# Kernel tuning notes

Measured on AMD Instinct MI355X. Metric: run time of the kernel, lower is better.

The kernel has to match this reference:

```python
import jax, jax.numpy as jnp
from jax import lax
import numpy as np

D_MODEL = 1024
BATCH = 2
SEQ = 16384
DEPTH = 4

EPS = 1e-6
NEG_INF = -1e30
FORCE = 1e4
HEAD_DIM = 64
D_MIX = D_MODEL
GDN_HEADS = D_MIX // 4 // HEAD_DIM
GDN_WIDTH = GDN_HEADS * HEAD_DIM
GDN_CONV = 4
GDN_CHUNK = 64
NSA_HEADS = D_MIX // 2 // HEAD_DIM
NSA_WIDTH = NSA_HEADS * HEAD_DIM
NSA_KV_HEADS = 2
NSA_GROUP = NSA_HEADS // NSA_KV_HEADS
NSA_KV_WIDTH = NSA_KV_HEADS * HEAD_DIM
CMP_STRIDE = 16
CMP_LEN = 2 * CMP_STRIDE
SLC_BLOCK = 64
N_SELECT = 16
WINDOW = 512
Q_BLOCK = 128
CONV_WIDTH = D_MIX - GDN_WIDTH - NSA_WIDTH
CONV_K = 3
ROPE_THETA = 500000.0
ROT_DIM = HEAD_DIM // 4
D_FF = ((8 * D_MODEL + 3 * 256 - 1) // (3 * 256)) * 256
IN_SIZES = (GDN_WIDTH, GDN_WIDTH, GDN_WIDTH, GDN_WIDTH, GDN_HEADS, GDN_HEADS,
            NSA_WIDTH, NSA_KV_WIDTH, NSA_KV_WIDTH, NSA_KV_WIDTH, NSA_KV_WIDTH, NSA_KV_WIDTH, NSA_KV_WIDTH,
            3 * NSA_HEADS, CONV_WIDTH, CONV_WIDTH, CONV_WIDTH)
D_IN = sum(IN_SIZES)


def rms_norm(x, gain):
    xf = x.astype(jnp.float32)
    y = xf * lax.rsqrt(jnp.mean(xf * xf, axis=-1, keepdims=True) + EPS)
    return (y * gain.astype(jnp.float32)).astype(x.dtype)


def l2_norm(x):
    return x * lax.rsqrt(jnp.sum(x * x, axis=-1, keepdims=True) + EPS)


def causal_depthwise_conv(x, w):
    k = w.shape[0]
    return lax.conv_general_dilated(x, w[:, None, :].astype(x.dtype), window_strides=(1,),
                                    padding=[(k - 1, 0)], dimension_numbers=("NWC", "WIO", "NWC"),
                                    feature_group_count=x.shape[-1])


def rope_tables(positions):
    inv = jnp.float32(ROPE_THETA) ** (-jnp.arange(0, ROT_DIM, 2, dtype=jnp.float32) / ROT_DIM)
    ang = positions.astype(jnp.float32)[..., None] * inv
    return jnp.cos(ang), jnp.sin(ang)


def apply_partial_rope(x, cos, sin):
    extra = x.ndim - 3
    shp = cos.shape[:2] + (1,) * extra + cos.shape[-1:]
    c, s = cos.reshape(shp), sin.reshape(shp)
    half = ROT_DIM // 2
    x1 = x[..., :half].astype(jnp.float32)
    x2 = x[..., half:ROT_DIM].astype(jnp.float32)
    rot = jnp.concatenate([x1 * c - x2 * s, x2 * c + x1 * s], axis=-1).astype(x.dtype)
    return jnp.concatenate([rot, x[..., ROT_DIM:]], axis=-1)


def masked_softmax(scores, mask):
    s = jnp.where(mask, scores.astype(jnp.float32), NEG_INF)
    return jnp.where(mask, jax.nn.softmax(s, axis=-1), 0.0)


def gated_delta_rule(q, k, v, g, beta):
    b, T, h, dk = q.shape
    dv = v.shape[-1]
    n = T // GDN_CHUNK
    q = l2_norm(q.astype(jnp.float32)) * (dk ** -0.5)
    k = l2_norm(k.astype(jnp.float32))
    v = v.astype(jnp.float32)

    def chunks(t):
        return t.reshape(b, n, GDN_CHUNK, h, t.shape[-1]).transpose(0, 3, 1, 2, 4)

    qc, kc, vc = chunks(q), chunks(k), chunks(v)
    gc = g.astype(jnp.float32).reshape(b, n, GDN_CHUNK, h).transpose(0, 3, 1, 2)
    bc = beta.astype(jnp.float32).reshape(b, n, GDN_CHUNK, h).transpose(0, 3, 1, 2)
    gcum = jnp.cumsum(gc, axis=-1)
    tril = jnp.tril(jnp.ones((GDN_CHUNK, GDN_CHUNK), dtype=bool))
    strict = jnp.tril(jnp.ones((GDN_CHUNK, GDN_CHUNK), dtype=bool), -1)
    diff = gcum[..., :, None] - gcum[..., None, :]
    decay = jnp.where(tril, jnp.exp(jnp.where(tril, diff, 0.0)), 0.0)
    kb = kc * bc[..., None]
    a = jnp.where(strict, jnp.einsum("bhncd,bhnsd->bhncs", kb, kc) * decay, 0.0)
    ia = a + jnp.eye(GDN_CHUNK, dtype=jnp.float32)
    rhs = jnp.concatenate([vc * bc[..., None], kb * jnp.exp(gcum)[..., None]], axis=-1)
    sol = lax.linalg.triangular_solve(ia, rhs, left_side=True, lower=True, unit_diagonal=True)
    u, w = sol[..., :dv], sol[..., dv:]
    qk = jnp.where(tril, jnp.einsum("bhncd,bhnsd->bhncs", qc, kc) * decay, 0.0)
    q_dec = qc * jnp.exp(gcum)[..., None]
    k_dec = kc * jnp.exp(gcum[..., -1:] - gcum)[..., None]
    g_last = jnp.exp(gcum[..., -1])

    def step(state, xs):
        u_i, w_i, qd_i, kd_i, qk_i, gl_i = xs
        v_new = u_i - w_i @ state
        o_i = qd_i @ state + qk_i @ v_new
        state = state * gl_i[..., None, None] + jnp.einsum("bhck,bhcv->bhkv", kd_i, v_new)
        return state, o_i

    xs = tuple(jnp.moveaxis(t, 2, 0) for t in (u, w, q_dec, k_dec, qk, g_last))
    s0 = jnp.zeros((b, h, dk, dv), jnp.float32)
    _, o = lax.scan(step, s0, xs)
    return o.transpose(1, 0, 3, 2, 4).reshape(b, T, h, dv)


def compress_blocks(t, pe, w1, w2):
    b, T, g, d = t.shape
    nb = T // CMP_STRIDE
    blk = t.reshape(b, nb, CMP_STRIDE, g, d)
    win = jnp.concatenate([blk[:, :-1], blk[:, 1:]], axis=2) + pe[:, None, :].astype(t.dtype)
    flat = win.transpose(0, 1, 3, 2, 4).reshape(b, nb - 1, g, CMP_LEN * d)
    return jax.nn.gelu(flat @ w1) @ w2


def nsa_attention(q, k_cmp, v_cmp, k_slc, v_slc, k_win, v_win, gate_logits, cos, sin,
                  q_gain, k_gain, cmp_pe, cmp_w1, cmp_w2):
    b, T = q.shape[:2]
    G, R, dh = NSA_KV_HEADS, NSA_GROUP, HEAD_DIM
    kv = lambda t: t.reshape(b, T, G, dh)
    qn = rms_norm(q.reshape(b, T, G, R, dh), q_gain)
    qr = apply_partial_rope(qn, cos, sin)
    kc = rms_norm(compress_blocks(kv(k_cmp), cmp_pe[0], cmp_w1[0], cmp_w2[0]), k_gain[0])
    vc = compress_blocks(kv(v_cmp), cmp_pe[1], cmp_w1[1], cmp_w2[1])
    ks = apply_partial_rope(rms_norm(kv(k_slc), k_gain[1]), cos, sin)
    kw = apply_partial_rope(rms_norm(kv(k_win), k_gain[2]), cos, sin)
    nslc = T // SLC_BLOCK
    n_sel = min(N_SELECT, nslc)
    ks_blk = ks.reshape(b, nslc, SLC_BLOCK, G, dh).transpose(0, 3, 1, 2, 4)
    vs_blk = kv(v_slc).reshape(b, nslc, SLC_BLOCK, G, dh).transpose(0, 3, 1, 2, 4)
    pad = ((0, 0), (WINDOW, 0), (0, 0), (0, 0))
    kw_pad, vw_pad = jnp.pad(kw, pad), jnp.pad(kv(v_win), pad)
    gates = jax.nn.sigmoid(gate_logits.astype(jnp.float32)).reshape(b, T, G, R, 3)
    nc = kc.shape[1]
    cmp_end = jnp.arange(nc) * CMP_STRIDE + CMP_LEN - 1
    ratio = SLC_BLOCK // CMP_STRIDE
    frac = jnp.minimum(CMP_LEN, SLC_BLOCK - CMP_STRIDE * jnp.arange(ratio)).astype(jnp.float32) / CMP_LEN
    scale = dh ** -0.5
    b_ix = jnp.arange(b)[:, None, None, None]
    g_ix = jnp.arange(G)[None, :, None, None]

    def block(i):
        s = i * Q_BLOCK
        tq = s + jnp.arange(Q_BLOCK)
        q_n = lax.dynamic_slice_in_dim(qn, s, Q_BLOCK, 1)
        q_r = lax.dynamic_slice_in_dim(qr, s, Q_BLOCK, 1)
        gt = lax.dynamic_slice_in_dim(gates, s, Q_BLOCK, 1)
        cmask = cmp_end[None, :] <= tq[:, None]
        p_c = masked_softmax(jnp.einsum("bqgrd,bcgd->bgrqc", q_n, kc) * scale, cmask)
        o_c = jnp.einsum("bgrqc,bcgd->bqgrd", p_c.astype(vc.dtype), vc)
        imp = jnp.pad(p_c.sum(axis=2), ((0, 0), (0, 0), (0, 0), (0, 1))).reshape(b, G, Q_BLOCK, nslc, ratio)
        own, spill = imp @ frac, imp @ (1.0 - frac)
        slc = own + jnp.pad(spill[..., :-1], ((0, 0), (0, 0), (0, 0), (1, 0)))
        cur = (tq // SLC_BLOCK)[:, None]
        j = jnp.arange(nslc)[None, :]
        forced = (j == 0) | (j == cur) | (j == cur - 1)
        score = jnp.where(forced, FORCE, jnp.where(j <= cur, slc, -FORCE))
        _, idx = lax.top_k(score, n_sel)
        k_g = ks_blk[b_ix, g_ix, idx].reshape(b, G, Q_BLOCK, n_sel * SLC_BLOCK, dh)
        v_g = vs_blk[b_ix, g_ix, idx].reshape(b, G, Q_BLOCK, n_sel * SLC_BLOCK, dh)
        kpos = (idx[..., None] * SLC_BLOCK + jnp.arange(SLC_BLOCK)).reshape(b, G, Q_BLOCK, -1)
        smask = (kpos <= tq[:, None])[:, :, None]
        p_s = masked_softmax(jnp.einsum("bqgrd,bgqkd->bgrqk", q_r, k_g) * scale, smask)
        o_s = jnp.einsum("bgrqk,bgqkd->bqgrd", p_s.astype(v_g.dtype), v_g)
        kb = lax.dynamic_slice_in_dim(kw_pad, s, Q_BLOCK + WINDOW, 1)
        vb = lax.dynamic_slice_in_dim(vw_pad, s, Q_BLOCK + WINDOW, 1)
        kpos_w = s - WINDOW + jnp.arange(Q_BLOCK + WINDOW)
        dist = tq[:, None] - kpos_w[None, :]
        wmask = (dist >= 0) & (dist < WINDOW) & (kpos_w >= 0)[None, :]
        p_w = masked_softmax(jnp.einsum("bqgrd,bkgd->bgrqk", q_r, kb) * scale, wmask)
        o_w = jnp.einsum("bgrqk,bkgd->bqgrd", p_w.astype(vb.dtype), vb)
        return (gt[..., 0:1] * o_c + gt[..., 1:2] * o_s + gt[..., 2:3] * o_w).astype(q.dtype)

    out = lax.map(block, jnp.arange(T // Q_BLOCK))
    return out.transpose(1, 0, 2, 3, 4, 5).reshape(b, T, NSA_WIDTH)


def setup_inputs(seed: int = 0) -> dict:
    key = jax.random.key(seed)
    ks = jax.random.split(key, 20)
    f32 = jnp.float32
    nrm = lambda k, shp, sc: jax.random.normal(k, shp, f32) * sc
    gain = lambda k, shp: 1.0 + 0.02 * jax.random.normal(k, shp, f32)
    dt = jnp.exp(jax.random.uniform(ks[5], (DEPTH, GDN_HEADS), f32) * (jnp.log(0.1) - jnp.log(0.001)) + jnp.log(0.001))
    return {
        "x": nrm(ks[0], (BATCH, SEQ, D_MODEL), 1.0),
        "positions": jnp.tile(jnp.arange(SEQ, dtype=jnp.int32)[None, :], (BATCH, 1)),
        "attn_norm": gain(ks[1], (DEPTH, D_MODEL)),
        "w_in": nrm(ks[2], (DEPTH, D_MODEL, D_IN), D_MODEL ** -0.5),
        "gdn_conv_w": nrm(ks[3], (DEPTH, GDN_CONV, 3 * GDN_WIDTH), GDN_CONV ** -0.5),
        "gdn_a_log": jnp.log(jax.random.uniform(ks[4], (DEPTH, GDN_HEADS), f32, 1.0, 16.0)),
        "gdn_dt_bias": dt + jnp.log(-jnp.expm1(-dt)),
        "gdn_norm": gain(ks[6], (DEPTH, HEAD_DIM)),
        "nsa_q_norm": gain(ks[7], (DEPTH, HEAD_DIM)),
        "nsa_k_norm": gain(ks[8], (DEPTH, 3, HEAD_DIM)),
        "nsa_cmp_pe": nrm(ks[9], (DEPTH, 2, CMP_LEN, HEAD_DIM), 0.1),
        "nsa_cmp_w1": nrm(ks[10], (DEPTH, 2, CMP_LEN * HEAD_DIM, HEAD_DIM), (CMP_LEN * HEAD_DIM) ** -0.5),
        "nsa_cmp_w2": nrm(ks[11], (DEPTH, 2, HEAD_DIM, HEAD_DIM), HEAD_DIM ** -0.5),
        "conv_w": nrm(ks[12], (DEPTH, CONV_K, CONV_WIDTH), CONV_K ** -0.5),
        "w_out": nrm(ks[13], (DEPTH, D_MIX, D_MODEL), D_MIX ** -0.5),
        "ffn_norm": gain(ks[14], (DEPTH, D_MODEL)),
        "w_gate_up": nrm(ks[15], (DEPTH, D_MODEL, 2 * D_FF), D_MODEL ** -0.5),
        "w_down": nrm(ks[16], (DEPTH, D_FF, D_MODEL), D_FF ** -0.5),
    }


def reference(x, positions, attn_norm, w_in, gdn_conv_w, gdn_a_log, gdn_dt_bias, gdn_norm,
# ... rest of the reference not shown
```

## Files before the change

### kernel.hip

```cpp
#include <hip/hip_runtime.h>
#include <hip/hip_cooperative_groups.h>
#include <cstdio>
#include <cstring>
namespace cg = cooperative_groups;

#ifndef ZTEST
#define ZTEST 0
#endif
typedef unsigned short u16;
typedef unsigned int u32;
typedef __attribute__((ext_vector_type(8))) short bf16x8;
typedef __attribute__((ext_vector_type(4))) short bf16x4;
typedef __attribute__((ext_vector_type(4))) float f32x4;

constexpr int NB = 2, T = 16384, NTOK = NB * T, DM = 1024, DFF = 2816, DEPTH = 4;
constexpr int PJ = 3072;
constexpr int C_GQ = 0, C_GK = 256, C_GV = 512, C_GZ = 768, C_NQ = 1024, C_KCMP = 1536, C_VCMP = 1664,
              C_KSLC = 1792, C_VSLC = 1920, C_KWIN = 2048, C_VWIN = 2176, C_CB = 2304, C_CC = 2560, C_CX = 2816;
constexpr size_t MiB = 1ull << 20;
constexpr size_t OFF_H = 0, OFF_PROJ = 64 * MiB, OFF_SMALL = 256 * MiB, OFF_W = 260 * MiB, OFF_GDN = 288 * MiB,
                 OFF_OG = 384 * MiB, OFF_OC = 416 * MiB, OFF_VT = 480 * MiB, OFF_KC = 496 * MiB, OFF_SEL = 497 * MiB,
                 OFF_ROPE = 499 * MiB, OFF_GL = 501 * MiB, OFF_CNT = 501 * MiB + 65536;
constexpr size_t W_IN = 0, W_OUT = 6553600, W_GU = 8650752, W_DOWN = 20185088, W_C1 = 25952256, W_C2 = 26476544;
constexpr int CHUNK_B = 49152;
constexpr float SC2 = 0.125f * 1.4426950408889634f;

struct Params {
  const float* x_in; const int* positions; const float* attn_norm; const float* w_in; const float* gdn_conv_w;
  const float* gdn_a_log; const float* gdn_dt_bias; const float* gdn_norm; const float* nsa_q_norm;
  const float* nsa_k_norm; const float* cmp_pe; const float* cmp_w1; const float* cmp_w2; const float* conv_w;
  const float* w_out; const float* ffn_norm; const float* w_gate_up; const float* w_down;
  float* out; char* ws;
};


__device__ __forceinline__ int otid() { int t = threadIdx.x; asm volatile("" : "+v"(t)); return t; }
__device__ __forceinline__ int obid() { int t = blockIdx.x; asm volatile("" : "+s"(t)); return t; }
typedef const __attribute__((address_space(4))) Params* KP;
__device__ __forceinline__ KP kargs() {
  KP k = (KP)__builtin_amdgcn_kernarg_segment_ptr();
  asm volatile("" : "+s"(k));
  return k;
}

typedef __bf16 bf2_t __attribute__((ext_vector_type(2)));
typedef float f2_t __attribute__((ext_vector_type(2)));
__device__ __forceinline__ u32 pack2(float a, float b) {
  f2_t v = {a, b};
  bf2_t r = __builtin_convertvector(v, bf2_t);
  return __builtin_bit_cast(u32, r);
}
__device__ __forceinline__ u16 f2bf(float f) { return (u16)(pack2(f, 0.f) & 0xffffu); }
__device__ __forceinline__ float bf2f(u16 h) { return __uint_as_float(((u32)h) << 16); }
__device__ __forceinline__ float wave_sum(float v) {
#pragma unroll
  for (int o = 32; o; o >>= 1) v += __shfl_xor(v, o);
  return v;
}
__device__ __forceinline__ float sigmoidf_(float x) { return 1.f / (1.f + __expf(-x)); }
__device__ __forceinline__ f32x4 mfma16(bf16x8 a, bf16x8 b, f32x4 c) {
  return __builtin_amdgcn_mfma_f32_16x16x32_bf16(a, b, c, 0, 0, 0);
}
__device__ __forceinline__ bf16x8 pack8(f32x4 a, f32x4 b) {
  union { bf16x8 v; u32 u[4]; } r;
  r.u[0] = pack2(a[0], a[1]); r.u[1] = pack2(a[2], a[3]);
  r.u[2] = pack2(b[0], b[1]); r.u[3] = pack2(b[2], b[3]);
  return r.v;
}

__device__ __forceinline__ void rmsnorm_rows(const float* __restrict__ x, const float* __restrict__ gain, u16* __restrict__ h) {
  int lane = otid() & 63;
  int gw = obid() * 4 + (otid() >> 6), nw = gridDim.x * 4;
  for (int row = gw; row < NTOK; row += nw) {
    const float4* xr = (const float4*)(x + (size_t)row * DM);
    float4 v[4];
    float ss = 0.f;
#pragma unroll
    for (int i = 0; i < 4; ++i) {
      v[i] = xr[lane + 64 * i];
      ss += v[i].x * v[i].x + v[i].y * v[i].y + v[i].z * v[i].z + v[i].w * v[i].w;
    }
    ss = wave_sum(ss);
    float rs = rsqrtf(ss * (1.f / DM) + 1e-6f);
#pragma unroll
    for (int i = 0; i < 4; ++i) {
      float4 g = ((const float4*)gain)[lane + 64 * i];
      uint2 o;
      o.x = pack2(v[i].x * rs * g.x, v[i].y * rs * g.y);
      o.y = pack2(v[i].z * rs * g.z, v[i].w * rs * g.w);
      *(uint2*)(h + (size_t)row * DM + (lane + 64 * i) * 4) = o;
    }
  }
}

struct MapId { __device__ int operator()(int n) const { return n; } };
struct MapIn {
  __device__ int operator()(int n) const {
    if (n < 1024) return n;
    if (n < 2304) return n + 8;
    if (n < 3072) return n + 32;
    if (n < 3080) return n - 3072 + 1024;
    if (n < 3104) return n - 3080 + 2312;
    return -1;
  }
};
struct MapGU {
  __device__ int operator()(int n) const {
    int grp = n >> 6, r = n & 63;
    return r < 32 ? grp * 32 + r : DFF + grp * 32 + (r - 32);
  }
};
template <class Map>
__device__ __forceinline__ void transpose_tile(const float* __restrict__ src, int lds_, Map map, u16* __restrict__ dst, int ldd, int n0,
                               int k0, float* t) {
  int tid = otid();
#pragma unroll 4
  for (int i = 0; i < 16; ++i) {
    int k = i * 4 + (tid >> 6), n = tid & 63;
    int sn = map(n0 + n);
    t[k * 65 + n] = sn >= 0 ? src[(size_t)(k0 + k) * lds_ + sn] : 0.f;
  }
  __syncthreads();
#pragma unroll 4
  for (int i = 0; i < 16; ++i) {
    int n = i * 4 + (tid >> 6), k = tid & 63;
    dst[(size_t)(n0 + n) * ldd + k0 + k] = f2bf(t[k * 65 + n]);
  }
  __syncthreads();
}

__device__ __forceinline__ void convert_weights(KP p, int l, char* smem) {
  float* t = (float*)smem;
  char* W = p->ws + OFF_W;
  const int J0 = 800, J1 = J0 + 256, J2 = J1 + 1408, J3 = J2 + 704, J4 = J3 + 64, J5 = J4 + 2;
  for (int job = obid(); job < J5; job += gridDim.x) {
    if (job < J0) {
      transpose_tile(p->w_in + (size_t)l * DM * 3104, 3104, MapIn(), (u16*)(W + W_IN), 1024, (job >> 4) * 64,
                     (job & 15) * 64, t);
    } else if (job < J1) {
      int j = job - J0;
      transpose_tile(p->w_out + (size_t)l * DM * DM, 1024, MapId(), (u16*)(W + W_OUT), 1024, (j >> 4) * 64,
                     (j & 15) * 64, t);
    } else if (job < J2) {
      int j = job - J1;
      transpose_tile(p->w_gate_up + (size_t)l * DM * 2 * DFF, 2 * DFF, MapGU(), (u16*)(W + W_GU), 1024, (j >> 4) * 64,
                     (j & 15) * 64, t);
    } else if (job < J3) {
      int j = job - J2;
      transpose_tile(p->w_down + (size_t)l * DFF * DM, 1024, MapId(), (u16*)(W + W_DOWN), DFF, (j / 44) * 64,
                     (j % 44) * 64, t);
    } else if (job < J4) {
      int j = job - J3;
      int which = j >> 5, kt = j & 31;
      transpose_tile(p->cmp_w1 + (size_t)(l * 2 + which) * 2048 * 64, 64, MapId(),
                     (u16*)(W + W_C1) + (size_t)which * 64 * 2048, 2048, 0, kt * 64, t);
    } else {
      int which = job - J4;
      transpose_tile(p->cmp_w2 + (size_t)(l * 2 + which) * 64 * 64, 64, MapId(), (u16*)(W + W_C2) + which * 4096, 64, 0,
                     0, t);
    }
  }
}

#define WAIT_VM(n) asm volatile("s_waitcnt vmcnt(" #n ")" ::: "memory")
#define RAW_BAR() do { asm volatile("s_waitcnt lgkmcnt(0)" ::: "memory"); __builtin_amdgcn_s_barrier(); } while (0)
typedef __attribute__((ext_vector_type(16))) float f32x16;
template <class Epi>
__device__ __forceinline__ void gemm_phase(const u16* __restrict__ A, int lda, const u16* __restrict__ Bt, int ldb, int K, int ntm,
                           int ntn, char* smem, Epi epi) {
  const int tid = otid(), lane = tid & 63, wv = tid >> 6;
  const int wm = wv >> 1, wn = wv & 1, l31 = lane & 31, hi = lane >> 5;
  const int ntiles = ntm * ntn, nk = K >> 5;
  const int lrow = tid >> 2, lc = tid & 3;
  const int woff = lrow * 64 + ((lc ^ ((lrow >> 2) & 3)) * 16);
  const int sw = (l31 >> 2) & 3;
  const int arow = (wm * 128 + l31) * 64, brow = 16384 + (wn * 64 + l31) * 64;
#define TILE_DECODE(id_, row0_, col0_, tn_)                                                  \
  do {                                                                                       \
    int xcd_ = (id_) & 7, loc_ = (id_) >> 3;                                                 \
    int per_rb_ = 8 * ntn;                                                                   \
    int rb_ = loc_ / per_rb_, rem_ = loc_ % per_rb_;                                         \
    int cb_ = rem_ >> 6, rem2_ = rem_ & 63;                                                  \
    int width_ = (cb_ + 1) * 8 <= ntn ? 8 : ntn - cb_ * 8;                                   \
    int tm_l_ = rb_ * 8 + rem2_ / width_;                                                    \
    tn_ = cb_ * 8 + rem2_ % width_;                                                          \
    row0_ = (tm_l_ * 8 + xcd_) * 256;                                                        \
    col0_ = tn_ * 128;                                                                       \
  } while (0)
#define G_LOAD(R, kt_)                                                       \
  do {                                                                       \
    R##a0 = *(const uint4*)(gA + (kt_) * 32);                                \
    R##a1 = *(const uint4*)(gA + a64 + (kt_) * 32);                          \
    R##a2 = *(const uint4*)(gA + 2 * a64 + (kt_) * 32);                      \
    R##a3 = *(const uint4*)(gA + 3 * a64 + (kt_) * 32);                      \
    R##b0 = *(const uint4*)(gB + (kt_) * 32);                                \
    R##b1 = *(const uint4*)(gB + b64 + (kt_) * 32);                          \
  } while (0)
#define G_WRITE(R, slot_)                                                    \
  do {                                                                       \
    char* st_ = smem + (slot_) * 24576 + woff;                               \
    *(uint4*)(st_) = R##a0;                                                  \
    *(uint4*)(st_ + 4096) = R##a1;                                           \
    *(uint4*)(st_ + 8192) = R##a2;                                           \
    *(uint4*)(st_ + 12288) = R##a3;                                          \
    *(uint4*)(st_ + 16384) = R##b0;                                          \
    *(uint4*)(st_ + 20480) = R##b1;                                          \
  } while (0)
#define G_KSTEP(st_, ks_)                                                                        \
  do {                                                                                           \
    const int po_ = (((ks_) * 2 + hi) ^ sw) * 16;                                                \
    bf16x8 b0_ = *(const bf16x8*)(st_ + brow + po_), b1_ = *(const bf16x8*)(st_ + brow + 2048 + po_); \
    bf16x8 a0_ = *(const bf16x8*)(st_ + arow + po_), a1_ = *(const bf16x8*)(st_ + arow + 2048 + po_); \
    bf16x8 a2_ = *(const bf16x8*)(st_ + arow + 4096 + po_), a3_ = *(const bf16x8*)(st_ + arow + 6144 + po_); \
    acc[0][0] = __builtin_amdgcn_mfma_f32_32x32x16_bf16(b0_, a0_, acc[0][0], 0, 0, 0);           \
    acc[0][1] = __builtin_amdgcn_mfma_f32_32x32x16_bf16(b1_, a0_, acc[0][1], 0, 0, 0);           \
    acc[1][0] = __builtin_amdgcn_mfma_f32_32x32x16_bf16(b0_, a1_, acc[1][0], 0, 0, 0);           \
    acc[1][1] = __builtin_amdgcn_mfma_f32_32x32x16_bf16(b1_, a1_, acc[1][1], 0, 0, 0);           \
    acc[2][0] = __builtin_amdgcn_mfma_f32_32x32x16_bf16(b0_, a2_, acc[2][0], 0, 0, 0);           \
    acc[2][1] = __builtin_amdgcn_mfma_f32_32x32x16_bf16(b1_, a2_, acc[2][1], 0, 0, 0);           \
    acc[3][0] = __builtin_amdgcn_mfma_f32_32x32x16_bf16(b0_, a3_, acc[3][0], 0, 0, 0);           \
    acc[3][1] = __builtin_amdgcn_mfma_f32_32x32x16_bf16(b1_, a3_, acc[3][1], 0, 0, 0);           \
  } while (0)
#define G_COMPUTE(slot_)                                   \
  do {                                                     \
    const char* st_ = smem + (slot_) * 24576;              \
    __builtin_amdgcn_s_setprio(1);                         \
    G_KSTEP(st_, 0); G_KSTEP(st_, 1);                      \
    __builtin_amdgcn_s_setprio(0);                         \
  } while (0)
#define G_ITER(u_, RN, sn_)                                                   \
  if (kt + (u_) < nk) {                                                       \
    const int k_ = kt + (u_);                                                 \
    if (k_ + 1 < nk) G_WRITE(RN, sn_);                                        \
    if (k_ + 3 < nk) G_LOAD(RN, k_ + 3);                                      \
    G_COMPUTE(u_);                                                            \
    RAW_BAR();                                                                \
  }
  const size_t a64 = (size_t)64 * lda, b64 = (size_t)64 * ldb;
  int id = obid();
  int row0 = 0, col0 = 0, tn = 0;
  const u16 *gA = A, *gB = Bt;
  uint4 R0a0, R0a1, R0a2, R0a3, R0b0, R0b1, R1a0, R1a1, R1a2, R1a3, R1b0, R1b1;
  if (id < ntiles) {
    TILE_DECODE(id, row0, col0, tn);
    gA = A + (size_t)(row0 + lrow) * lda + lc * 8;
    gB = Bt + (size_t)(col0 + lrow) * ldb + lc * 8;
    G_LOAD(R0, 0);
    G_LOAD(R1, 1);
  }
  while (id < ntiles) {
    f32x16 acc[4][2];
#pragma unroll
    for (int m = 0; m < 4; ++m)
#pragma unroll
      for (int n = 0; n < 2; ++n)
#pragma unroll
        for (int r = 0; r < 16; ++r) acc[m][n][r] = 0.f;
    G_WRITE(R0, 0);
    G_LOAD(R0, 2);
    RAW_BAR();
    for (int kt = 0; kt < nk; kt += 2) {
      G_ITER(0, R1, 1)
      G_ITER(1, R0, 0)
    }
    const int erow = row0 + wm * 128 + l31, ecol = col0 + wn * 64 + hi * 4, etn = tn;
    id += gridDim.x;
    if (id < ntiles) {
      TILE_DECODE(id, row0, col0, tn);
      gA = A + (size_t)(row0 + lrow) * lda + lc * 8;
      gB = Bt + (size_t)(col0 + lrow) * ldb + lc * 8;
      G_LOAD(R0, 0);
      G_LOAD(R1, 1);
    }
    epi(acc, erow, ecol, etn);
  }
}

struct EpiInProj {
  u16* proj; float* small_;
  __device__ __forceinline__ void operator()(f32x16 (&acc)[4][2], int rbase, int cbase, int tn) const {
    if (tn < 24) {
#pragma unroll
      for (int m = 0; m < 4; ++m)
#pragma unroll
        for (int n = 0; n < 2; ++n)
#pragma unroll
          for (int g = 0; g < 4; ++g) {
            uint2 o;
            o.x = pack2(acc[m][n][g * 4 + 0], acc[m][n][g * 4 + 1]);
            o.y = pack2(acc[m][n][g * 4 + 2], acc[m][n][g * 4 + 3]);
            *(uint2*)(proj + (size_t)(rbase + m * 32) * PJ + cbase + n * 32 + g * 8) = o;
          }
    } else {
#pragma unroll
      for (int m = 0; m < 4; ++m)
#pragma unroll
        for (int g = 0; g < 4; ++g) {
          int c = cbase + g * 8 - 3072;
          if (c < 32)
            *(float4*)(small_ + (size_t)(rbase + m * 32) * 32 + c) =
                make_float4(acc[m][0][g * 4 + 0], acc[m][0][g * 4 + 1], acc[m][0][g * 4 + 2], acc[m][0][g * 4 + 3]);
        }
    }
  }
};
struct EpiResid {
  const float* xin; float* xout;
  __device__ __forceinline__ void operator()(f32x16 (&acc)[4][2], int rbase, int cbase, int tn) const {
#pragma unroll
    for (int m = 0; m < 4; ++m)
#pragma unroll
      for (int n = 0; n < 2; ++n)
#pragma unroll
        for (int g = 0; g < 4; ++g) {
          size_t idx = (size_t)(rbase + m * 32) * DM + cbase + n * 32 + g * 8;
          float4 x = *(const float4*)(xin + idx);
          x.x += acc[m][n][g * 4 + 0]; x.y += acc[m][n][g * 4 + 1]; x.z += acc[m][n][g * 4 + 2]; x.w += acc[m][n][g * 4 + 3];
          *(float4*)(xout + idx) = x;
        }
  }
};
struct EpiSwiGLU {
  u16* act;
  __device__ __forceinline__ void operator()(f32x16 (&acc)[4][2], int rbase, int cbase, int tn) const {
    int grp = cbase >> 6, c4 = cbase & 7;
#pragma unroll
    for (int m = 0; m < 4; ++m)
#pragma unroll
      for (int g = 0; g < 4; ++g) {
        float v[4];
#pragma unroll
        for (int r = 0; r < 4; ++r) {
          float gt = acc[m][0][g * 4 + r], up = acc[m][1][g * 4 + r];
          v[r] = gt / (1.f + __expf(-gt)) * up;
        }
        uint2 o;
        o.x = pack2(v[0], v[1]);
        o.y = pack2(v[2], v[3]);
        *(uint2*)(act + (size_t)(rbase + m * 32) * DFF + grp * 32 + g * 8 + c4) = o;
      }
  }
};

__device__ __forceinline__ void gdn_chunk_prep(KP p, int l, char* smem, int job) {
  const int b = job >> 10, h = (job >> 8) & 3, c = job & 255;
  const int tid = otid(), lane = tid & 63, wv = tid >> 6;
  float* sq = (float*)smem;
  float* sk = sq + 64 * 65;
  float* sv = sk + 64 * 65;
  float* sA = sv + 64 * 65;
  float* sgc = sA + 64 * 64;
  float* sbeta = sgc + 64;
  float* seg = sbeta + 64;
  float* sf2 = seg + 64;
  const u16* proj = (const u16*)(p->ws + OFF_PROJ);
  const float* small_ = (const float*)(p->ws + OFF_SMALL);
  const size_t tok0 = (size_t)b * T + c * 64;
  char* cb = p->ws + OFF_GDN + (size_t)((b * 4 + h) * 256 + c) * CHUNK_B;
  float* UT = (float*)cb;
  u16* NW = (u16*)(cb + 16384);
  u16* QD = (u16*)(cb + 24576);
  u16* KDT = (u16*)(cb + 32768);
  u16* QKM = (u16*)(cb + 40960);
  {
    int d = lane, i0 = wv * 16;
#pragma unroll
    for (int seg_ = 0; seg_ < 3; ++seg_) {
      int ch = seg_ * 256 + h * 64 + d;
      const float* cw = p->gdn_conv_w + (size_t)l * 4 * 768 + ch;
      float w0 = cw[0], w1 = cw[768], w2 = cw[1536], w3 = cw[2304];
      float* dst = seg_ == 0 ? sq : (seg_ == 1 ? sk : sv);
      float x0 = 0, x1 = 0, x2 = 0;
      int tl = c * 64 + i0;
      if (tl - 3 >= 0) x0 = bf2f(proj[(tok0 + i0 - 3) * PJ + ch]);
      if (tl - 2 >= 0) x1 = bf2f(proj[(tok0 + i0 - 2) * PJ + ch]);
      if (tl - 1 >= 0) x2 = bf2f(proj[(tok0 + i0 - 1) * PJ + ch]);
      for (int i = 0; i < 16; ++i) {
        float x3 = bf2f(proj[(tok0 + i0 + i) * PJ + ch]);
        float y = w0 * x0 + w1 * x1 + w2 * x2 + w3 * x3;
        dst[(i0 + i) * 65 + d] = y / (1.f + __expf(-y));
        x0 = x1; x1 = x2; x2 = x3;
      }
    }
  }
  if (tid < 64) {
    float gb = small_[(tok0 + tid) * 32 + h], ga = small_[(tok0 + tid) * 32 + 4 + h];
    float xx = ga + p->gdn_dt_bias[l * 4 + h];
    float sp = fmaxf(xx, 0.f) + log1pf(__expf(-fabsf(xx)));
    float g = -__expf(p->gdn_a_log[l * 4 + h]) * sp;
#pragma unroll
    for (int o = 1; o < 64; o <<= 1) {
      float t = __shfl_up(g, o);
      if (lane >= o) g += t;
    }
    float beta = sigmoidf_(gb);
    float eg = __expf(g);
    sgc[tid] = g; sbeta[tid] = beta; seg[tid] = eg; sf2[tid] = beta * eg;
    if (tid == 63) ((float*)(p->ws + OFF_GL))[(b * 4 + h) * 256 + c] = eg;
  }
  __syncthreads();
  if (tid < 128) {
    float* rowp = (tid < 64 ? sq : sk) + (tid & 63) * 65;
    float ss = 0.f;
#pragma unroll 16
    for (int d = 0; d < 64; ++d) ss += rowp[d] * rowp[d];
    const float sc = rsqrtf(ss + 1e-6f) * (tid < 64 ? 0.125f : 1.f);
#pragma unroll 16
    for (int d = 0; d < 64; ++d) rowp[d] *= sc;
  }
  __syncthreads();
  {
    int ti = tid >> 4, tj = tid & 15;
    float kk[4][4], qk[4][4];
#pragma unroll
    for (int a = 0; a < 4; ++a)
#pragma unroll
      for (int bb = 0; bb < 4; ++bb) { kk[a][bb] = 0.f; qk[a][bb] = 0.f; }
    if (tj <= ti) {
      for (int d = 0; d < 64; ++d) {
        float ki[4], kj[4], qi[4];
#pragma unroll
        for (int a = 0; a < 4; ++a) {
          ki[a] = sk[(ti * 4 + a) * 65 + d];
          qi[a] = sq[(ti * 4 + a) * 65 + d];
          kj[a] = sk[(tj * 4 + a) * 65 + d];
        }
#pragma unroll
        for (int a = 0; a < 4; ++a)
#pragma unroll
          for (int bb = 0; bb < 4; ++bb) { kk[a][bb] += ki[a] * kj[bb]; qk[a][bb] += qi[a] * kj[bb]; }
      }
    }
#pragma unroll
    for (int a = 0; a < 4; ++a) {
      int i = ti * 4 + a;
      float gi = sgc[i], bi = sbeta[i];
      uint2 o;
      float qv[4];
#pragma unroll
      for (int bb = 0; bb < 4; ++bb) {
        int j = tj * 4 + bb;
        float dec = (j <= i) ? __expf(gi - sgc[j]) : 0.f;
        sA[i * 64 + j] = (j < i) ? bi * kk[a][bb] * dec : 0.f;
        qv[bb] = qk[a][bb] * dec;
      }
      o.x = pack2(qv[0], qv[1]); o.y = pack2(qv[2], qv[3]);
      *(uint2*)(QKM + i * 64 + tj * 4) = o;
    }
  }
  {
    float gl = sgc[63];
    for (int idx = tid; idx < 4096; idx += 256) {
      int i = idx >> 6, d = idx & 63;
      QD[idx] = f2bf(sq[i * 65 + d] * seg[i]);
      KDT[idx] = f2bf(sk[d * 65 + i] * __expf(gl - sgc[d]));
    }
  }
  __syncthreads();
  if (tid < 128) {
    int cidx = tid;
    const float* src = cidx < 64 ? sv + cidx : sk + (cidx - 64);
    const float* fac = cidx < 64 ? sbeta : sf2;
    float x[64];
#pragma unroll
    for (int i = 0; i < 64; ++i) {
      float s0 = src[i * 65] * fac[i], s1 = 0.f, s2 = 0.f, s3 = 0.f;
#pragma unroll
      for (int j = 0; j < i; ++j) {
        if ((j & 3) == 0) s0 -= sA[i * 64 + j] * x[j];
        else if ((j & 3) == 1) s1 -= sA[i * 64 + j] * x[j];
        else if ((j & 3) == 2) s2 -= sA[i * 64 + j] * x[j];
        else s3 -= sA[i * 64 + j] * x[j];
      }
      x[i] = (s0 + s1) + (s2 + s3);
    }
    if (cidx < 64) {
#pragma unroll
      for (int i = 0; i < 64; i += 4) *(float4*)(UT + cidx * 64 + i) = make_float4(x[i], x[i + 1], x[i + 2], x[i + 3]);
    } else {
#pragma unroll
      for (int i = 0; i < 64; ++i) NW[i * 64 + (cidx - 64)] = f2bf(-x[i]);
    }
  }
  __syncthreads();
}

__device__ __forceinline__ void gdn_scan(KP p, char* smem, int sid) {
  const int b = sid >> 4, h = (sid >> 2) & 3, v0 = (sid & 3) * 16;
  const int tid = otid(), lane = tid & 63, wv = tid >> 6, l15 = lane & 15, quad = lane >> 4;
  u16* Sb = (u16*)smem;
  u16* Vb = Sb + 16 * 72;
  f32x4 S = {0.f, 0.f, 0.f, 0.f};
  { u32 z0 = 0u; asm volatile("" : "+v"(z0)); *(uint2*)(Sb + l15 * 72 + 16 * wv + quad * 4) = make_uint2(z0, z0); }
  __syncthreads();
  const char* gbase = p->ws + OFF_GDN + (size_t)((b * 4 + h) * 256) * CHUNK_B;
  const float* GL = (const float*)(p->ws + OFF_GL) + (b * 4 + h) * 256;
  float* OG = (float*)(p->ws + OFF_OG);
  const int arow = (16 * wv + l15) * 64 + quad * 8;
  f32x4 u, un;
  bf16x8 wA[2], qdA[2], qkA[2], kdA[2], wAn[2], qdAn[2], qkAn[2], kdAn[2];
  float gl, gln;
  {
    const char* cb = gbase;
    u = *(const f32x4*)((const float*)cb + (v0 + l15) * 64 + 16 * wv + quad * 4);
#pragma unroll
    for (int ks = 0; ks < 2; ++ks) {
      wA[ks] = *(const bf16x8*)((const u16*)(cb + 16384) + arow + ks * 32);
      qdA[ks] = *(const bf16x8*)((const u16*)(cb + 24576) + arow + ks * 32);
      kdA[ks] = *(const bf16x8*)((const u16*)(cb + 32768) + arow + ks * 32);
      qkA[ks] = *(const bf16x8*)((const u16*)(cb + 40960) + arow + ks * 32);
    }
    gl = GL[0];
  }
  for (int c = 0; c < 256; ++c) {
    if (c + 1 < 256) {
      const char* cb = gbase + (size_t)(c + 1) * CHUNK_B;
      un = *(const f32x4*)((const float*)cb + (v0 + l15) * 64 + 16 * wv + quad * 4);
#pragma unroll
      for (int ks = 0; ks < 2; ++ks) {
        wAn[ks] = *(const bf16x8*)((const u16*)(cb + 16384) + arow + ks * 32);
        qdAn[ks] = *(const bf16x8*)((const u16*)(cb + 24576) + arow + ks * 32);
        kdAn[ks] = *(const bf16x8*)((const u16*)(cb + 32768) + arow + ks * 32);
        qkAn[ks] = *(const bf16x8*)((const u16*)(cb + 40960) + arow + ks * 32);
      }
      gln = GL[c + 1];
    }
    bf16x8 sB0 = *(const bf16x8*)(Sb + l15 * 72 + quad * 8);
    bf16x8 sB1 = *(const bf16x8*)(Sb + l15 * 72 + 32 + quad * 8);
    f32x4 vn = u;
    vn = mfma16(wA[0], sB0, vn);
    vn = mfma16(wA[1], sB1, vn);
    f32x4 o = {0.f, 0.f, 0.f, 0.f};
    o = mfma16(qdA[0], sB0, o);
    o = mfma16(qdA[1], sB1, o);
    *(uint2*)(Vb + l15 * 72 + 16 * wv + quad * 4) = make_uint2(pack2(vn[0], vn[1]), pack2(vn[2], vn[3]));
    __syncthreads();
    bf16x8 vB0 = *(const bf16x8*)(Vb + l15 * 72 + quad * 8);
    bf16x8 vB1 = *(const bf16x8*)(Vb + l15 * 72 + 32 + quad * 8);
    o = mfma16(qkA[0], vB0, o);
    o = mfma16(qkA[1], vB1, o);
    S[0] *= gl; S[1] *= gl; S[2] *= gl; S[3] *= gl;
    S = mfma16(kdA[0], vB0, S);
    S = mfma16(kdA[1], vB1, S);
    *(uint2*)(Sb + l15 * 72 + 16 * wv + quad * 4) = make_uint2(pack2(S[0], S[1]), pack2(S[2], S[3]));
    size_t orow = (size_t)b * T + c * 64 + 16 * wv + quad * 4;
#pragma unroll
    for (int r = 0; r < 4; ++r) OG[(orow + r) * 256 + h * 64 + v0 + l15] = o[r];
    __syncthreads();
    u = un; gl = gln;
#pragma unroll
    for (int ks = 0; ks < 2; ++ks) { wA[ks] = wAn[ks]; qdA[ks] = qdAn[ks]; kdA[ks] = kdAn[ks]; qkA[ks] = qkAn[ks]; }
  }
}

__device__ __forceinline__ void gdn_finalize(KP p, int l) {
  const int lane = otid() & 63;
  int gw = obid() * 4 + (otid() >> 6), nw = gridDim.x * 4;
  const float* OG = (const float*)(p->ws + OFF_OG);
  const u16* proj = (const u16*)(p->ws + OFF_PROJ);
  u16* mix = (u16*)(p->ws + OFF_H);
  float gn = p->gdn_norm[l * 64 + lane];
  for (int row = gw; row < NTOK * 4; row += nw) {
    int t = row >> 2, h = row & 3;
    float o = OG[(size_t)t * 256 + h * 64 + lane];
    float ss = wave_sum(o * o);
    float z = bf2f(proj[(size_t)t * PJ + C_GZ + h * 64 + lane]);
    float y = o * rsqrtf(ss * (1.f / 64.f) + 1e-6f) * gn * (z / (1.f + __expf(-z)));
    mix[(size_t)t * DM + h * 64 + lane] = f2bf(ZTEST == 4 ? 0.f : y);
  }
}

__device__ __forceinline__ void rope_table(KP p) {
  float* rp = (float*)(p->ws + OFF_ROPE);
  int gt = obid() * blockDim.x + otid(), nt = gridDim.x * blockDim.x;
  for (int idx = gt; idx < NTOK * 8; idx += nt) {
// ... 723 lines not shown
```

Baseline: 10.61 ms.

## Interleave LDS reads, LDS writes and global prefetch with MFMAs in GEMM main loop

Rewrites the GEMM k-loop to use a single register prefetch set and two LDS slots instead of two register sets. Inside each k-tile step the MFMAs are interleaved with the fragment loads for the next sub-step, the LDS stores of the prefetched tile and the global load of tile k+2, with sched_barriers pinning the order. The goal is to hide LDS and global latency behind matrix math and to cut register pressure. The trade-off is a shorter prefetch distance (2 tiles instead of 3), and on the last iterations the global load is clamped so it reloads a tile that is already in flight.

```diff
diff --git a/kernel.hip b/kernel.hip
--- a/kernel.hip
+++ b/kernel.hip
@@ -206,47 +206,51 @@
     *(uint4*)(st_ + 16384) = R##b0;                                          \
     *(uint4*)(st_ + 20480) = R##b1;                                          \
   } while (0)
-#define G_KSTEP(st_, ks_)                                                                        \
+#define MF(accv, bv, av) accv = __builtin_amdgcn_mfma_f32_32x32x16_bf16(bv, av, accv, 0, 0, 0)
+#define SB() __builtin_amdgcn_sched_barrier(0)
+#define G_ITER(kt_)                                                                              \
   do {                                                                                           \
-    const int po_ = (((ks_) * 2 + hi) ^ sw) * 16;                                                \
-    bf16x8 b0_ = *(const bf16x8*)(st_ + brow + po_), b1_ = *(const bf16x8*)(st_ + brow + 2048 + po_); \
-    bf16x8 a0_ = *(const bf16x8*)(st_ + arow + po_), a1_ = *(const bf16x8*)(st_ + arow + 2048 + po_); \
-    bf16x8 a2_ = *(const bf16x8*)(st_ + arow + 4096 + po_), a3_ = *(const bf16x8*)(st_ + arow + 6144 + po_); \
-    acc[0][0] = __builtin_amdgcn_mfma_f32_32x32x16_bf16(b0_, a0_, acc[0][0], 0, 0, 0);           \
-    acc[0][1] = __builtin_amdgcn_mfma_f32_32x32x16_bf16(b1_, a0_, acc[0][1], 0, 0, 0);           \
-    acc[1][0] = __builtin_amdgcn_mfma_f32_32x32x16_bf16(b0_, a1_, acc[1][0], 0, 0, 0);           \
-    acc[1][1] = __builtin_amdgcn_mfma_f32_32x32x16_bf16(b1_, a1_, acc[1][1], 0, 0, 0);           \
-    acc[2][0] = __builtin_amdgcn_mfma_f32_32x32x16_bf16(b0_, a2_, acc[2][0], 0, 0, 0);           \
-    acc[2][1] = __builtin_amdgcn_mfma_f32_32x32x16_bf16(b1_, a2_, acc[2][1], 0, 0, 0);           \
-    acc[3][0] = __builtin_amdgcn_mfma_f32_32x32x16_bf16(b0_, a3_, acc[3][0], 0, 0, 0);           \
-    acc[3][1] = __builtin_amdgcn_mfma_f32_32x32x16_bf16(b1_, a3_, acc[3][1], 0, 0, 0);           \
+    const char* st_ = smem + ((kt_) & 1) * 24576;                                                \
+    char* wr_ = smem + (((kt_) + 1) & 1) * 24576 + woff;                                         \
+    const int p0_ = ((0 + hi) ^ sw) * 16, p1_ = ((2 + hi) ^ sw) * 16;                            \
+    bf16x8 b00 = *(const bf16x8*)(st_ + brow + p0_), b01 = *(const bf16x8*)(st_ + brow + 2048 + p0_); \
+    bf16x8 a00 = *(const bf16x8*)(st_ + arow + p0_), a01 = *(const bf16x8*)(st_ + arow + 2048 + p0_); \
+    bf16x8 a02 = *(const bf16x8*)(st_ + arow + 4096 + p0_), a03 = *(const bf16x8*)(st_ + arow + 6144 + p0_); \
+    SB();                                                                                        \
+    MF(acc[0][0], b00, a00); MF(acc[0][1], b01, a00);                                            \
+    bf16x8 b10 = *(const bf16x8*)(st_ + brow + p1_), b11 = *(const bf16x8*)(st_ + brow + 2048 + p1_); \
+    SB();                                                                                        \
+    MF(acc[1][0], b00, a01); MF(acc[1][1], b01, a01);                                            \
+    bf16x8 a10 = *(const bf16x8*)(st_ + arow + p1_), a11 = *(const bf16x8*)(st_ + arow + 2048 + p1_); \
+    SB();                                                                                        \
+    MF(acc[2][0], b00, a02); MF(acc[2][1], b01, a02);                                            \
+    bf16x8 a12 = *(const bf16x8*)(st_ + arow + 4096 + p1_), a13 = *(const bf16x8*)(st_ + arow + 6144 + p1_); \
+    SB();                                                                                        \
+    MF(acc[3][0], b00, a03); MF(acc[3][1], b01, a03);                                            \
+    *(uint4*)(wr_) = R0a0; *(uint4*)(wr_ + 4096) = R0a1;                                         \
+    SB();                                                                                        \
+    MF(acc[0][0], b10, a10); MF(acc[0][1], b11, a10);                                            \
+    *(uint4*)(wr_ + 8192) = R0a2; *(uint4*)(wr_ + 12288) = R0a3;                                 \
+    SB();                                                                                        \
+    MF(acc[1][0], b10, a11); MF(acc[1][1], b11, a11);                                            \
+    *(uint4*)(wr_ + 16384) = R0b0; *(uint4*)(wr_ + 20480) = R0b1;                                \
+    SB();                                                                                        \
+    MF(acc[2][0], b10, a12); MF(acc[2][1], b11, a12);                                            \
+    { const int kl_ = (kt_) + 2 < nk ? (kt_) + 2 : nk - 1; G_LOAD(R0, kl_); }                    \
+    SB();                                                                                        \
+    MF(acc[3][0], b10, a13); MF(acc[3][1], b11, a13);                                            \
+    RAW_BAR();                                                                                   \
   } while (0)
-#define G_COMPUTE(slot_)                                   \
-  do {                                                     \
-    const char* st_ = smem + (slot_) * 24576;              \
-    __builtin_amdgcn_s_setprio(1);                         \
-    G_KSTEP(st_, 0); G_KSTEP(st_, 1);                      \
-    __builtin_amdgcn_s_setprio(0);                         \
-  } while (0)
-#define G_ITER(u_, RN, sn_)                                                   \
-  if (kt + (u_) < nk) {                                                       \
-    const int k_ = kt + (u_);                                                 \
-    if (k_ + 1 < nk) G_WRITE(RN, sn_);                                        \
-    if (k_ + 3 < nk) G_LOAD(RN, k_ + 3);                                      \
-    G_COMPUTE(u_);                                                            \
-    RAW_BAR();                                                                \
-  }
   const size_t a64 = (size_t)64 * lda, b64 = (size_t)64 * ldb;
   int id = obid();
   int row0 = 0, col0 = 0, tn = 0;
   const u16 *gA = A, *gB = Bt;
-  uint4 R0a0, R0a1, R0a2, R0a3, R0b0, R0b1, R1a0, R1a1, R1a2, R1a3, R1b0, R1b1;
+  uint4 R0a0, R0a1, R0a2, R0a3, R0b0, R0b1;
   if (id < ntiles) {
     TILE_DECODE(id, row0, col0, tn);
     gA = A + (size_t)(row0 + lrow) * lda + lc * 8;
     gB = Bt + (size_t)(col0 + lrow) * ldb + lc * 8;
     G_LOAD(R0, 0);
-    G_LOAD(R1, 1);
   }
   while (id < ntiles) {
     f32x16 acc[4][2];
@@ -257,12 +261,11 @@
 #pragma unroll
         for (int r = 0; r < 16; ++r) acc[m][n][r] = 0.f;
     G_WRITE(R0, 0);
-    G_LOAD(R0, 2);
+    G_LOAD(R0, 1);
     RAW_BAR();
-    for (int kt = 0; kt < nk; kt += 2) {
-      G_ITER(0, R1, 1)
-      G_ITER(1, R0, 0)
-    }
+    __builtin_amdgcn_s_setprio(1);
+    for (int kt = 0; kt < nk; ++kt) G_ITER(kt);
+    __builtin_amdgcn_s_setprio(0);
     const int erow = row0 + wm * 128 + l31, ecol = col0 + wn * 64 + hi * 4, etn = tn;
     id += gridDim.x;
     if (id < ntiles) {
@@ -270,7 +273,6 @@
       gA = A + (size_t)(row0 + lrow) * lda + lc * 8;
       gB = Bt + (size_t)(col0 + lrow) * ldb + lc * 8;
       G_LOAD(R0, 0);
-      G_LOAD(R1, 1);
     }
     epi(acc, erow, ecol, etn);
   }
```

After: 10.57 ms. About the same (-0.4%).
